# Performance work log

Measured on AMD Instinct MI355X. Metric: run time of the kernel, lower is better.

The kernel has to match this reference:

```python
"""Hybrid diffusion / flow-matching backbone block over latent tokens with an un-noised context prefix.

Inputs:
  x      (BATCH, SEQ, D_MODEL)      noisy latent tokens (flattened GRID_W-wide latent grid)
  c      (BATCH, D_MODEL)           per-sample conditioning vector (timestep + pooled condition)
  ctx    (BATCH, CTX_LEN, D_MODEL)  context token sequence (prefix of the same trunk)
  c_ctx  (D_MODEL,)                 learned constant conditioning vector for context tokens
  + per-layer parameters (stacked over layers / over layers of the same mixer type)
Output:
  (BATCH, SEQ, D_MODEL) latent stream after DEPTH interleaved layers and a final RMSNorm.

Layer i uses token mixer (i mod 2): 0 = differential attention (dense, 2-D axial rotary),
1 = windowed grouped-query attention (+-128 tokens, learned per-head sink, banded blocks).
Each mixer branch is Mamba-style widened: the single combined input projection also emits
a SiLU gate path that multiplies the branch output before the output projection.
"""
import math
import jax, jax.numpy as jnp
from jax import lax

D_MODEL = 1024
BATCH = 32
SEQ = 2048
DEPTH = 2

GRID_W = 64
CTX_LEN = 256
HEAD_DIM = 64
A_HEADS = D_MODEL // (2 * HEAD_DIM)
A_WIDTH = A_HEADS * 2 * HEAD_DIM
A_IN_WIDTH = 4 * A_WIDTH
B_HEADS = D_MODEL // HEAD_DIM
B_KV_HEADS = 4
B_GROUP = B_HEADS // B_KV_HEADS
B_WIDTH = B_HEADS * HEAD_DIM
B_KV_WIDTH = B_KV_HEADS * HEAD_DIM
B_IN_WIDTH = 2 * B_WIDTH + 2 * B_KV_WIDTH
MIX_WIDTH = A_WIDTH
WINDOW = 128
Q_BLOCK = 128
BAND = Q_BLOCK + 2 * WINDOW
ROPE_THETA = 10000.0
NORM_EPS = 1e-6
SUBLN_EPS = 1e-5
NEG_INF = -1e30
ATTN_SCALE = HEAD_DIM ** -0.5
N_A_LAYERS = (DEPTH + 1) // 2
N_B_LAYERS = DEPTH // 2


def rms_norm(x, g, eps=NORM_EPS):
    x32 = x.astype(jnp.float32)
    y = x32 * lax.rsqrt(jnp.mean(x32 * x32, axis=-1, keepdims=True) + eps)
    return (y * g.astype(jnp.float32)).astype(x.dtype)


def modulate(h, shift, scale):
    return h * (1.0 + scale) + shift


def axial_angles(rows, rot_dim=HEAD_DIM):
    '''Rotary angles for row = t // GRID_W and col = t % GRID_W; half of rot_dim per axis.
    Returns two arrays of shape (rows*GRID_W, rot_dim // 4).'''
    row = jnp.repeat(jnp.arange(rows, dtype=jnp.int32), GRID_W).astype(jnp.float32)
    col = jnp.tile(jnp.arange(GRID_W, dtype=jnp.int32), rows).astype(jnp.float32)
    axis_dim = rot_dim // 2
    inv_freq = ROPE_THETA ** (-jnp.arange(0, axis_dim, 2, dtype=jnp.float32) / axis_dim)
    return row[:, None] * inv_freq, col[:, None] * inv_freq


def rope_1d(x, ang):
    ang = ang.reshape(ang.shape[:1] + (1,) * (x.ndim - 3) + ang.shape[1:])
    cos, sin = jnp.cos(ang), jnp.sin(ang)
    x1, x2 = jnp.split(x.astype(jnp.float32), 2, axis=-1)
    return jnp.concatenate([x1 * cos - x2 * sin, x2 * cos + x1 * sin], axis=-1).astype(x.dtype)


def rope_axial(x, ang_r, ang_c):
    xr, xc = jnp.split(x, 2, axis=-1)
    return jnp.concatenate([rope_1d(xr, ang_r), rope_1d(xc, ang_c)], axis=-1)


def diff_attention_mixer(hx, hc, w_in, lq1, lk1, lq2, lk2, subln_g, layer_idx, with_ctx_out, ang_r, ang_c):
    '''Differential attention: softmax(Q1K1) - lambda * softmax(Q2K2) weights V.
    Latent queries: one softmax over [all context keys, all latent keys]; context queries: context keys only.'''
    B, S, _ = hx.shape
    nblk = S // Q_BLOCK
    lam_init = 0.8 - 0.6 * math.exp(-0.3 * layer_idx)
    f32 = jnp.float32
    lam = (jnp.exp(jnp.sum(lq1.astype(f32) * lk1.astype(f32)))
           - jnp.exp(jnp.sum(lq2.astype(f32) * lk2.astype(f32))) + lam_init)

    def split(p):
        q, k, v, g = jnp.split(p, [A_WIDTH, 2 * A_WIDTH, 3 * A_WIDTH], axis=-1)
        lead = p.shape[:2]
        return (q.reshape(lead + (A_HEADS, 2, HEAD_DIM)),
                k.reshape(lead + (A_HEADS, 2, HEAD_DIM)),
                v.reshape(lead + (A_HEADS, 2 * HEAD_DIM)), g)

    qx, kx, vx, gx = split(hx @ w_in)
    qc, kc, vc, gc = split(hc @ w_in)
    qx = rope_axial(qx, ang_r, ang_c)
    kx = rope_axial(kx, ang_r, ang_c)
    k_all = jnp.concatenate([kc, kx], axis=1)
    v_all = jnp.concatenate([vc, vx], axis=1)

    def attend(qb, keys, vals):
        s = jnp.einsum('bqhmd,bkhmd->bhmqk', qb, keys).astype(f32) * ATTN_SCALE
        p = jax.nn.softmax(s, axis=-1)
        a = p[:, :, 0] - lam * p[:, :, 1]
        return jnp.einsum('bhqk,bkhe->bqhe', a.astype(vals.dtype), vals)

    q_blocks = qx.reshape(B, nblk, Q_BLOCK, A_HEADS, 2, HEAD_DIM).swapaxes(0, 1)
    ox = lax.map(lambda qb: attend(qb, k_all, v_all), q_blocks)
    ox = ox.swapaxes(0, 1).reshape(B, S, A_HEADS, 2 * HEAD_DIM)

    def finish(o, g):
        o = rms_norm(o, subln_g, SUBLN_EPS) * (1.0 - lam_init)
        return o.reshape(o.shape[:2] + (A_WIDTH,)) * jax.nn.silu(g)

    out_x = finish(ox, gx)
    out_c = finish(attend(qc, kc, vc), gc) if with_ctx_out else None
    return out_x, out_c


def window_gqa_mixer(hx, hc, w_in, sink, with_ctx_out, ang_r, ang_c):
    '''Windowed grouped-query attention with a learned per-head sink logit.
    Latent queries: one softmax over [all context keys, latent keys within +-WINDOW, sink];
    context queries: [all context keys, sink].'''
    B, S, _ = hx.shape
    nblk = S // Q_BLOCK
    f32 = jnp.float32

    def split(p):
        q, k, v, g = jnp.split(p, [B_WIDTH, B_WIDTH + B_KV_WIDTH, B_WIDTH + 2 * B_KV_WIDTH], axis=-1)
        lead = p.shape[:2]
        return (q.reshape(lead + (B_KV_HEADS, B_GROUP, HEAD_DIM)),
                k.reshape(lead + (B_KV_HEADS, HEAD_DIM)),
                v.reshape(lead + (B_KV_HEADS, HEAD_DIM)), g)

    qx, kx, vx, gx = split(hx @ w_in)
    qc, kc, vc, gc = split(hc @ w_in)
    qx = rope_axial(qx, ang_r, ang_c)
    kx = rope_axial(kx, ang_r, ang_c)
    n_ctx = kc.shape[1]
    sink_f = sink.astype(f32).reshape(B_KV_HEADS, B_GROUP)[None, :, :, None, None]

    def sink_softmax(s):
        sb = jnp.broadcast_to(sink_f, s.shape[:-1] + (1,))
        return jax.nn.softmax(jnp.concatenate([s, sb], axis=-1), axis=-1)[..., :-1]

    pad = ((0, 0), (WINDOW, WINDOW), (0, 0), (0, 0))
    kp = jnp.pad(kx, pad)
    vp = jnp.pad(vx, pad)
    q_blocks = qx.reshape(B, nblk, Q_BLOCK, B_KV_HEADS, B_GROUP, HEAD_DIM).swapaxes(0, 1)

    def block(args):
        qb, i = args
        start = i * Q_BLOCK
        kb = lax.dynamic_slice_in_dim(kp, start, BAND, axis=1)
        vb = lax.dynamic_slice_in_dim(vp, start, BAND, axis=1)
        qpos = start + jnp.arange(Q_BLOCK)
        kpos = start - WINDOW + jnp.arange(BAND)
        mask = ((jnp.abs(qpos[:, None] - kpos[None, :]) <= WINDOW)
                & (kpos >= 0)[None, :] & (kpos < S)[None, :])
        s_band = jnp.einsum('bqhgd,bjhd->bhgqj', qb, kb).astype(f32) * ATTN_SCALE
        s_band = jnp.where(mask, s_band, NEG_INF)
        s_ctx = jnp.einsum('bqhgd,bjhd->bhgqj', qb, kc).astype(f32) * ATTN_SCALE
        p = sink_softmax(jnp.concatenate([s_ctx, s_band], axis=-1)).astype(vb.dtype)
        return (jnp.einsum('bhgqj,bjhd->bqhgd', p[..., :n_ctx], vc)
                + jnp.einsum('bhgqj,bjhd->bqhgd', p[..., n_ctx:], vb))

    ox = lax.map(block, (q_blocks, jnp.arange(nblk)))
    out_x = ox.swapaxes(0, 1).reshape(B, S, B_WIDTH) * jax.nn.silu(gx)
    out_c = None
    if with_ctx_out:
        s = jnp.einsum('bqhgd,bjhd->bhgqj', qc, kc).astype(f32) * ATTN_SCALE
        p = sink_softmax(s).astype(vc.dtype)
        oc = jnp.einsum('bhgqj,bjhd->bqhgd', p, vc)
        out_c = oc.reshape(oc.shape[:2] + (B_WIDTH,)) * jax.nn.silu(gc)
    return out_x, out_c


def setup_inputs(seed: int = 0) -> dict:
    key = jax.random.key(seed)
    ks = jax.random.split(key, 17)
    nrm = jax.random.normal
    f32 = jnp.float32
    return {
        'x': nrm(ks[0], (BATCH, SEQ, D_MODEL), f32),
        'c': nrm(ks[1], (BATCH, D_MODEL), f32),
        'ctx': nrm(ks[2], (BATCH, CTX_LEN, D_MODEL), f32),
        'c_ctx': nrm(ks[3], (D_MODEL,), f32),
        'w_mod': nrm(ks[4], (DEPTH, D_MODEL, 3 * D_MODEL), f32) * D_MODEL ** -0.5,
        'b_mod': 0.01 * nrm(ks[5], (DEPTH, 3 * D_MODEL), f32),
        'norm_g': 1.0 + 0.02 * nrm(ks[6], (DEPTH, D_MODEL), f32),
        'w_o': nrm(ks[7], (DEPTH, MIX_WIDTH, D_MODEL), f32) * MIX_WIDTH ** -0.5,
        'a_w_in': nrm(ks[8], (N_A_LAYERS, D_MODEL, A_IN_WIDTH), f32) * D_MODEL ** -0.5,
        'a_lambda_q1': 0.1 * nrm(ks[9], (N_A_LAYERS, HEAD_DIM), f32),
        'a_lambda_k1': 0.1 * nrm(ks[10], (N_A_LAYERS, HEAD_DIM), f32),
        'a_lambda_q2': 0.1 * nrm(ks[11], (N_A_LAYERS, HEAD_DIM), f32),
        'a_lambda_k2': 0.1 * nrm(ks[12], (N_A_LAYERS, HEAD_DIM), f32),
        'a_subln_g': 1.0 + 0.02 * nrm(ks[13], (N_A_LAYERS, 2 * HEAD_DIM), f32),
        'b_w_in': nrm(ks[14], (N_B_LAYERS, D_MODEL, B_IN_WIDTH), f32) * D_MODEL ** -0.5,
        'b_sink': 0.5 * nrm(ks[15], (N_B_LAYERS, B_HEADS), f32),
        'final_g': 1.0 + 0.02 * nrm(ks[16], (D_MODEL,), f32),
    }


def reference(x, c, ctx, c_ctx, w_mod, b_mod, norm_g, w_o, a_w_in, a_lambda_q1, a_lambda_k1,
              a_lambda_q2, a_lambda_k2, a_subln_g, b_w_in, b_sink, final_g):
    n_tokens = x.shape[1]
    rows = n_tokens // GRID_W
    ang_r, ang_c = axial_angles(rows)
    sc = jax.nn.silu(c)
    sctx = jax.nn.silu(c_ctx)
    for i in range(DEPTH):
        last = i == DEPTH - 1
        shift_x, scale_x, gate_x = jnp.split(sc @ w_mod[i] + b_mod[i], 3, axis=-1)
        shift_c, scale_c, gate_c = jnp.split(sctx @ w_mod[i] + b_mod[i], 3, axis=-1)
        hx = modulate(rms_norm(x, norm_g[i]), shift_x[:, None], scale_x[:, None])
        hc = modulate(rms_norm(ctx, norm_g[i]), shift_c, scale_c)
        j = i // 2
        if i % 2 == 0:
            ox, oc = diff_attention_mixer(hx, hc, a_w_in[j], a_lambda_q1[j], a_lambda_k1[j],
                                          a_lambda_q2[j], a_lambda_k2[j], a_subln_g[j], i,
                                          not last, ang_r, ang_c)
        else:
            ox, oc = window_gqa_mixer(hx, hc, b_w_in[j], b_sink[j], not last, ang_r, ang_c)
        x = x + gate_x[:, None] * (ox @ w_o[i])
        if not last:
            ctx = ctx + gate_c * (oc @ w_o[i])
    return rms_norm(x, final_g)
```

## Files before the change

### kernel.hip

```cpp
#include <hip/hip_runtime.h>
#include <hip/hip_cooperative_groups.h>
#include <cstdio>
#include <cstdint>
namespace cg = cooperative_groups;
namespace pg8 {
#define PG8_LAS __attribute__((address_space(3)))
typedef unsigned short bf16_t;
typedef short bf16x8 __attribute__((ext_vector_type(8)));
typedef float f32x4 __attribute__((ext_vector_type(4)));
typedef unsigned u32x4 __attribute__((ext_vector_type(4)));
constexpr int BM = 256, BK = 64, HALF = 128, HTB = HALF * BK * 2  , STAGE_BYTES = 8 * HTB, NXCD = 8, WGM = 8;

__host__ __device__ __forceinline__ int lds_byte(int r, int c) { const int st = (r >> 4) * 2 + (c >> 5), rr = r & 15, cc = c & 31, ob = rr * 64 + cc * 2; return st * 1024 + (ob ^ (((ob >> 9) & 1) << 5)); }
__host__ __device__ __forceinline__ void stage_rc(int b, int& R, int& C) { const int st = b / 1024, sb = b % 1024, swz = sb ^ (((sb >> 9) & 1) << 5); R = (st >> 1) * 16 + swz / 64; C = (st & 1) * 32 + (swz % 64) / 2; }
__host__ __device__ __forceinline__ int perm32(int rho) { const int n = rho >> 4, i = rho & 15; return 8 * (i >> 2) + 4 * n + (i & 3); }

struct Unit { int pm, pn; };
struct Gemm { const bf16_t* A; const bf16_t* Bt; int M, N, K; };

struct StaticOrder {
    int nM, nN, nwg, G, c;
    __host__ __device__ void init(int M, int N, int G_, int c_) { nM = M / BM; nN = N / BM; nwg = nM * nN; G = G_; c = c_; }
    __host__ __device__ bool next(int i, Unit& u) const {
        const long L = (long)i * G + c; if (L >= nwg) return false;
// ... 146 lines not shown
typedef short s16x4 __attribute__((ext_vector_type(4)));
typedef float f32x4 __attribute__((ext_vector_type(4)));
typedef float f32x16 __attribute__((ext_vector_type(16)));
typedef unsigned u32x4 __attribute__((ext_vector_type(4)));
typedef unsigned u32x2 __attribute__((ext_vector_type(2)));
typedef float f32x2_t __attribute__((ext_vector_type(2)));
typedef __bf16 bf16x2_t __attribute__((ext_vector_type(2)));

constexpr size_t MiB = 1u << 20;
constexpr size_t WS_PAR = 0;
constexpr size_t WS_COS = 4096, WS_SIN = WS_COS + 2048 * 32 * 4;
constexpr size_t WS_MODX = 1 * MiB;
constexpr size_t WS_MODC = 2 * MiB;
constexpr size_t WS_WA = 4 * MiB;
constexpr size_t WS_WB = 12 * MiB;
constexpr size_t WS_WO = 18 * MiB;
constexpr size_t WS_CTX1 = 32 * MiB;
constexpr size_t WS_H = 64 * MiB;
constexpr size_t WS_AO = 208 * MiB;
constexpr size_t WS_QKV = 352 * MiB;
constexpr size_t WS_END = 928 * MiB;

constexpr int LDS_BYTES = 147456;
constexpr int NWAVES = 8;

__device__ __forceinline__ unsigned f2bf(float f) { unsigned u = __builtin_bit_cast(unsigned, f); return (u + 0x7fffu + ((u >> 16) & 1u)) >> 16; }
__device__ __forceinline__ unsigned pk2(float lo, float hi) { f32x2_t v = {lo, hi}; bf16x2_t b = __builtin_convertvector(v, bf16x2_t); return __builtin_bit_cast(unsigned, b); }
__device__ __forceinline__ float bf2f(unsigned short h) { return __builtin_bit_cast(float, (unsigned)h << 16); }
__device__ __forceinline__ float wave_sum(float v) {
#pragma unroll
    for (int o = 1; o < 64; o <<= 1) v += __shfl_xor(v, o);
    return v;
}
__device__ __forceinline__ float fast_exp2(float x) { return __builtin_amdgcn_exp2f(x); }
__device__ __forceinline__ float silu_f(float g) { return g * __builtin_amdgcn_rcpf(1.0f + fast_exp2(-g * LOG2E)); }

struct EpiIn {
    static constexpr bool PERM = true, AFTER_DRAIN = false;
    bf16* O; int ldc; int row_off, col_off; int rope_end, q_end, n_lat; const float* cosT; const float* sinT;
    __device__ __forceinline__ void operator()(const pg8::f32x4 (&acc)[2][2][4][2], const pg8::Unit& u, int wr, int wc, int fr, int fq) const {
        const int colt = col_off + u.pn * 256;
        const bool rope = colt < rope_end;
        const float sc = colt < q_end ? QSCALE : 1.0f;
        const int row0 = row_off + u.pm * 256 + wr * 64 + fr;
        const int col0 = colt + wc * 32 + 8 * fq;
        const bool lat = (row_off + u.pm * 256) < n_lat;
        const float sgn = fq < 2 ? -1.0f : 1.0f;
        const int tabc = (wc & 1) * 16 + 8 * (fq & 1);
#pragma unroll
        for (int ai = 0; ai < 2; ++ai)
#pragma unroll
            for (int m = 0; m < 4; ++m) {
                const int row = row0 + ai * 128 + m * 16;
                bf16* rowp = O + (size_t)row * ldc + col0;
                f32x4 c0 = {1.f, 1.f, 1.f, 1.f}, c1 = c0, s0 = {0.f, 0.f, 0.f, 0.f}, s1 = s0;
                const bool dorope = rope && lat;
                if (dorope) {
                    const int t = row & (SEQ - 1);
                    c0 = *(const f32x4*)(cosT + t * 32 + tabc); c1 = *(const f32x4*)(cosT + t * 32 + tabc + 4);
                    s0 = *(const f32x4*)(sinT + t * 32 + tabc) * sgn; s1 = *(const f32x4*)(sinT + t * 32 + tabc + 4) * sgn;
                }
#pragma unroll
                for (int bj = 0; bj < 2; ++bj) {
                    f32x4 v0 = acc[ai][bj][m][0], v1 = acc[ai][bj][m][1];
                    if (dorope) {
                        f32x4 p0, p1;
#pragma unroll
                        for (int e = 0; e < 4; ++e) { p0[e] = __shfl_xor(v0[e], 32); p1[e] = __shfl_xor(v1[e], 32); }
                        v0 = v0 * c0 + p0 * s0; v1 = v1 * c1 + p1 * s1;
                    }
                    v0 = v0 * sc; v1 = v1 * sc;
                    u32x4 w; w.x = pk2(v0[0], v0[1]); w.y = pk2(v0[2], v0[3]); w.z = pk2(v1[0], v1[1]); w.w = pk2(v1[2], v1[3]);
                    *(u32x4*)(rowp + bj * 128) = w;
                }
            }
    }
};
struct EpiOut {
    static constexpr bool PERM = false, AFTER_DRAIN = false;
    const float* base_lat; const float* base_ctx; float* out_lat; float* out_ctx; const float* gate_lat; const float* gate_ctx; int n_lat;
    __device__ __forceinline__ void operator()(const pg8::f32x4 (&acc)[2][2][4][2], const pg8::Unit& u, int wr, int wc, int fr, int fq) const {
        const int rowt = u.pm * 256;
        const bool lat = rowt < n_lat;
        const float* g = lat ? gate_lat + (size_t)(rowt >> 11) * 3072 : gate_ctx;
        const float* bs = lat ? base_lat + (size_t)rowt * DM : base_ctx + (size_t)(rowt - n_lat) * DM;
        float* op = lat ? out_lat + (size_t)rowt * DM : out_ctx + (size_t)(rowt - n_lat) * DM;
        const int col0 = u.pn * 256 + wc * 32 + 4 * fq;
        f32x4 gv[2][2];
#pragma unroll
        for (int bj = 0; bj < 2; ++bj)
#pragma unroll
            for (int n = 0; n < 2; ++n) gv[bj][n] = *(const f32x4*)(g + col0 + bj * 128 + n * 16);
#pragma unroll
        for (int ai = 0; ai < 2; ++ai)
#pragma unroll
            for (int m = 0; m < 4; ++m) {
                const size_t off = (size_t)(wr * 64 + fr + ai * 128 + m * 16) * DM + col0;
#pragma unroll
                for (int bj = 0; bj < 2; ++bj)
#pragma unroll
                    for (int n = 0; n < 2; ++n) {
                        const f32x4 b4 = *(const f32x4*)(bs + off + bj * 128 + n * 16);
                        *(f32x4*)(op + off + bj * 128 + n * 16) = b4 + gv[bj][n] * acc[ai][bj][m][n];
                    }
            }
    }
};

__device__ __forceinline__ unsigned off_b(unsigned row, unsigned ch) { return 256u * row + 16u * (ch ^ (((row & 3u) << 2) | ((row >> 2) & 3u))); }
__device__ __forceinline__ int crow(int r, int hi) { return (r & 3) + 8 * (r >> 2) + 4 * hi; }
__device__ __forceinline__ s16x4 tr_read(const LAS unsigned char* p) { return __builtin_bit_cast(s16x4, __builtin_amdgcn_ds_read_tr16_b64_v4i16((LAS s16x4*)p)); }

__device__ __forceinline__ void qk_tile(f32x16& s0, f32x16& s1, const LAS unsigned char* img, const unsigned (&koff)[4], const bf16x8 (&qf)[4]) {
    s0 = f32x16{}; s1 = f32x16{};
#pragma unroll
    for (int d0 = 0; d0 < 4; ++d0) {
        const bf16x8 a0 = *(const LAS bf16x8*)(img + koff[d0]);
        const bf16x8 a1 = *(const LAS bf16x8*)(img + koff[d0] + 8192);
        s0 = __builtin_amdgcn_mfma_f32_32x32x16_bf16(a0, qf[d0], s0, 0, 0, 0);
        s1 = __builtin_amdgcn_mfma_f32_32x32x16_bf16(a1, qf[d0], s1, 0, 0, 0);
    }
}
__device__ __forceinline__ float softmax_tile(f32x16& s0, f32x16& s1, float& m, float& l, bf16x8 (&pw)[4]) {
    float tmax = fmaxf(s0[0], s1[0]);
#pragma unroll
    for (int r = 1; r < 16; ++r) tmax = fmaxf(tmax, fmaxf(s0[r], s1[r]));
    tmax = fmaxf(tmax, __shfl_xor(tmax, 32));
    const float mnew = fmaxf(m, tmax);
    const float alpha = fast_exp2(m - mnew);
    m = mnew;
    float ps = 0.f;
#pragma unroll
    for (int r = 0; r < 16; ++r) { s0[r] = fast_exp2(s0[r] - mnew); s1[r] = fast_exp2(s1[r] - mnew); ps += s0[r] + s1[r]; }
    l = l * alpha + ps;
#pragma unroll
    for (int c = 0; c < 4; ++c) {
        u32x4 w;
        if (c < 2) { const int b = 8 * (c & 1); w.x = pk2(s0[b], s0[b + 1]); w.y = pk2(s0[b + 2], s0[b + 3]); w.z = pk2(s0[b + 4], s0[b + 5]); w.w = pk2(s0[b + 6], s0[b + 7]); }
        else       { const int b = 8 * (c & 1); w.x = pk2(s1[b], s1[b + 1]); w.y = pk2(s1[b + 2], s1[b + 3]); w.z = pk2(s1[b + 4], s1[b + 5]); w.w = pk2(s1[b + 6], s1[b + 7]); }
        pw[c] = __builtin_bit_cast(bf16x8, w);
    }
    return alpha;
}
template <int NDB>
__device__ __forceinline__ void pv_tile(f32x16 (&o)[NDB], const LAS unsigned char* vimg, const unsigned (&vb)[2][NDB], const bf16x8 (&pw)[4]) {
#pragma unroll
    for (int db = 0; db < NDB; ++db)
#pragma unroll
        for (int c = 0; c < 4; ++c) {
            const s16x4 lo = tr_read(vimg + vb[0][db] + 4096 * c);
            const s16x4 hi = tr_read(vimg + vb[1][db] + 4096 * c);
            const bf16x8 a = (bf16x8){lo[0], lo[1], lo[2], lo[3], hi[0], hi[1], hi[2], hi[3]};
            o[db] = __builtin_amdgcn_mfma_f32_32x32x16_bf16(a, pw[c], o[db], 0, 0, 0);
        }
}
template <int NDB>
__device__ __forceinline__ void make_vb(unsigned (&vb)[2][NDB], int lane, int chbase) {
    const unsigned hi = lane >> 5, blk = (lane >> 4) & 1, q4 = (lane & 15) >> 2, p = lane & 3;
#pragma unroll
    for (int t = 0; t < 2; ++t)
#pragma unroll
        for (int db = 0; db < NDB; ++db)
            vb[t][db] = off_b(8 * t + 4 * hi + q4, chbase + 4 * db + 2 * blk + (p >> 1)) + 8 * (p & 1);
}

__device__ __forceinline__ void diff_attn_unit(LAS unsigned char* lds, const bf16* __restrict__ QKV, bf16* __restrict__ AO, int rowq0, int ctx_row0, int lat_row0, int T, int h,
                                               float lam, const float* __restrict__ subln_g) {
    const int tid = threadIdx.x, lane = tid & 63, wid = __builtin_amdgcn_readfirstlane(tid >> 6), r32 = lane & 31, hi = lane >> 5;
    const int map = wid >> 2, qg = wid & 3;
    const int qrow = rowq0 + qg * 32 + r32;
    bf16x8 qf[4];
    {
        const bf16* qp = QKV + (size_t)qrow * NA + h * 128 + map * 64 + hi * 8;
#pragma unroll
        for (int d0 = 0; d0 < 4; ++d0) qf[d0] = *(const bf16x8*)(qp + d0 * 16);
    }
    unsigned koff[4];
    {
        const unsigned kx = ((r32 & 3) << 2) | ((r32 >> 2) & 3);
#pragma unroll
        for (int d0 = 0; d0 < 4; ++d0) koff[d0] = 256u * r32 + 16u * ((unsigned)(8 * map + 2 * d0 + hi) ^ kx);
    }
    unsigned vb[2][4]; make_vb<4>(vb, lane, 0);
    const int srow = tid >> 4, sch = tid & 15;
    const unsigned sdst0 = off_b(srow, sch), sdst1 = off_b(srow + 32, sch);
    const bf16* kcol = QKV + 1024 + h * 128 + sch * 8;
    const bf16* vcol = QKV + 2048 + h * 128 + sch * 8;
    u32x4 kr0, kr1, vr0, vr1;
#define DA_LOAD(t) do { const size_t kr_ = (size_t)(((t) < 4 ? ctx_row0 + (t) * 64 : lat_row0 + ((t) - 4) * 64) + srow) * NA; \
        kr0 = *(const u32x4*)(kcol + kr_); kr1 = *(const u32x4*)(kcol + kr_ + (size_t)32 * NA); vr0 = *(const u32x4*)(vcol + kr_); vr1 = *(const u32x4*)(vcol + kr_ + (size_t)32 * NA); } while (0)
#define DA_STORE(st) do { LAS unsigned char* b_ = lds + (st) * 32768; *(LAS u32x4*)(b_ + sdst0) = kr0; *(LAS u32x4*)(b_ + sdst1) = kr1; \
        *(LAS u32x4*)(b_ + 16384 + sdst0) = vr0; *(LAS u32x4*)(b_ + 16384 + sdst1) = vr1; } while (0)
    f32x16 o[4]; o[0] = f32x16{}; o[1] = f32x16{}; o[2] = f32x16{}; o[3] = f32x16{};
    float m = -1e30f, l = 0.f;
    DA_LOAD(0); DA_STORE(0); __syncthreads();
    for (int t = 0; t < T; ++t) {
        const bool more = t + 1 < T;
        if (more) DA_LOAD(t + 1);
        const LAS unsigned char* img = lds + (t & 1) * 32768;
        f32x16 s0, s1; bf16x8 pw[4];
        qk_tile(s0, s1, img, koff, qf);
        const float alpha = softmax_tile(s0, s1, m, l, pw);
        if (__any(alpha != 1.0f)) {
#pragma unroll
            for (int db = 0; db < 4; ++db) o[db] = o[db] * alpha;
        }
        pv_tile<4>(o, img + 16384, vb, pw);
        if (more) DA_STORE((t + 1) & 1);
        __syncthreads();
    }
#undef DA_LOAD
#undef DA_STORE
    l += __shfl_xor(l, 32);
    LAS float* X = (LAS float*)(lds + qg * 17408);
    if (map == 1) {
        const float inv = lam / l;
#pragma unroll
        for (int db = 0; db < 4; ++db)
#pragma unroll
            for (int r = 0; r < 16; ++r) X[(db * 16 + r) * 64 + lane] = o[db][r] * inv;
    }
    __syncthreads();
    if (map == 0) {
        const float inv = 1.0f / l;
        float ss = 0.f;
#pragma unroll
        for (int db = 0; db < 4; ++db)
#pragma unroll
            for (int r = 0; r < 16; ++r) { const float v = o[db][r] * inv - X[(db * 16 + r) * 64 + lane]; o[db][r] = v; ss += v * v; }
        ss += __shfl_xor(ss, 32);
        const float rstd = __builtin_amdgcn_rsqf(ss * (1.0f / 128.0f) + 1e-5f) * 0.8f;
        asm volatile("s_waitcnt lgkmcnt(0)" ::: "memory");
#pragma unroll
        for (int db = 0; db < 4; ++db)
#pragma unroll
            for (int k = 0; k < 4; ++k) {
                f32x4 y; y[0] = o[db][4 * k] * rstd; y[1] = o[db][4 * k + 1] * rstd; y[2] = o[db][4 * k + 2] * rstd; y[3] = o[db][4 * k + 3] * rstd;
                *(LAS f32x4*)(X + r32 * 132 + 32 * db + 8 * k + 4 * hi) = y;
            }
        asm volatile("s_waitcnt lgkmcnt(0)" ::: "memory");
        const int dc = 8 * (lane & 15);
        const f32x4 sg0 = *(const f32x4*)(subln_g + dc), sg1 = *(const f32x4*)(subln_g + dc + 4);
        const int rbase = rowq0 + qg * 32;
#pragma unroll 2
        for (int i = 0; i < 8; ++i) {
            const int rr = 4 * i + (lane >> 4);
            const f32x4 y0 = *(const LAS f32x4*)(X + rr * 132 + dc), y1 = *(const LAS f32x4*)(X + rr * 132 + dc + 4);
            const u32x4 g4 = *(const u32x4*)(QKV + (size_t)(rbase + rr) * NA + 3072 + h * 128 + dc);
            float gf[8];
            gf[0] = __builtin_bit_cast(float, g4.x << 16); gf[1] = __builtin_bit_cast(float, g4.x & 0xffff0000u);
            gf[2] = __builtin_bit_cast(float, g4.y << 16); gf[3] = __builtin_bit_cast(float, g4.y & 0xffff0000u);
            gf[4] = __builtin_bit_cast(float, g4.z << 16); gf[5] = __builtin_bit_cast(float, g4.z & 0xffff0000u);
            gf[6] = __builtin_bit_cast(float, g4.w << 16); gf[7] = __builtin_bit_cast(float, g4.w & 0xffff0000u);
            u32x4 w;
            w.x = pk2(y0[0] * sg0[0] * silu_f(gf[0]), y0[1] * sg0[1] * silu_f(gf[1]));
            w.y = pk2(y0[2] * sg0[2] * silu_f(gf[2]), y0[3] * sg0[3] * silu_f(gf[3]));
            w.z = pk2(y1[0] * sg1[0] * silu_f(gf[4]), y1[1] * sg1[1] * silu_f(gf[5]));
            w.w = pk2(y1[2] * sg1[2] * silu_f(gf[6]), y1[3] * sg1[3] * silu_f(gf[7]));
            *(u32x4*)(AO + (size_t)(rbase + rr) * DM + h * 128 + dc) = w;
        }
    }
    __syncthreads();
}

__device__ __forceinline__ void win_attn_unit(LAS unsigned char* lds, const bf16* __restrict__ QKV, bf16* __restrict__ AO, int b, int kvh, int qb, const float* __restrict__ sink) {
    const int tid = threadIdx.x, lane = tid & 63, wid = __builtin_amdgcn_readfirstlane(tid >> 6), r32 = lane & 31, hi = lane >> 5;
    const int g = wid & 3, rg = wid >> 2, head = kvh * 4 + g;
    const int qpos = qb * 64 + rg * 32 + r32;
    const int qrow = b * SEQ + qpos;
    bf16x8 qf[4];
    {
        const bf16* qp = QKV + (size_t)qrow * NBW + head * 64 + hi * 8;
#pragma unroll
        for (int d0 = 0; d0 < 4; ++d0) qf[d0] = *(const bf16x8*)(qp + d0 * 16);
    }
    unsigned koff[4];
    {
        const unsigned kx = ((r32 & 3) << 2) | ((r32 >> 2) & 3);
#pragma unroll
        for (int d0 = 0; d0 < 4; ++d0) koff[d0] = 256u * r32 + 16u * ((unsigned)(2 * d0 + hi) ^ kx);
    }
    unsigned vb[2][2]; make_vb<2>(vb, lane, 8);
    const int srow = tid >> 4, sch = tid & 15;
    const unsigned sdst0 = off_b(srow, sch), sdst1 = off_b(srow + 32, sch);
    const bf16* scol = QKV + (sch < 8 ? 1024 + kvh * 64 + sch * 8 : 1280 + kvh * 64 + (sch - 8) * 8);
    const int kt_lo = qb - 2 < 0 ? 0 : qb - 2, kt_hi = qb + 2 > 31 ? 31 : qb + 2;
    const int T = 4 + (kt_hi - kt_lo + 1);
    const int ctx_row0 = NLAT + b * CTXL, lat_row0 = b * SEQ;
    u32x4 r0, r1;
#define WA_LOAD(t) do { const size_t kr_ = (size_t)(((t) < 4 ? ctx_row0 + (t) * 64 : lat_row0 + (kt_lo + (t) - 4) * 64) + srow) * NBW; \
        r0 = *(const u32x4*)(scol + kr_); r1 = *(const u32x4*)(scol + kr_ + (size_t)32 * NBW); } while (0)
#define WA_STORE(st) do { LAS unsigned char* b_ = lds + (st) * 16384; *(LAS u32x4*)(b_ + sdst0) = r0; *(LAS u32x4*)(b_ + sdst1) = r1; } while (0)
    f32x16 o[2]; o[0] = f32x16{}; o[1] = f32x16{};
    float m = -1e30f, l = 0.f;
    WA_LOAD(0); WA_STORE(0); __syncthreads();
    for (int t = 0; t < T; ++t) {
        const bool more = t + 1 < T;
        if (more) WA_LOAD(t + 1);
        const LAS unsigned char* img = lds + (t & 1) * 16384;
        f32x16 s0, s1; bf16x8 pw[4];
        qk_tile(s0, s1, img, koff, qf);
        if (t >= 4) {
            const int kt = kt_lo + t - 4;
            if (kt == qb - 2 || kt == qb + 2) {
                const int kbase = kt * 64 - qpos;
#pragma unroll
                for (int r = 0; r < 16; ++r) {
                    const int d0_ = kbase + crow(r, hi), d1_ = d0_ + 32;
                    if (d0_ > 128 || d0_ < -128) s0[r] = -1e30f;
                    if (d1_ > 128 || d1_ < -128) s1[r] = -1e30f;
                }
            }
        }
        const float alpha = softmax_tile(s0, s1, m, l, pw);
        if (__any(alpha != 1.0f)) { o[0] = o[0] * alpha; o[1] = o[1] * alpha; }
        pv_tile<2>(o, img, vb, pw);
        if (more) WA_STORE((t + 1) & 1);
        __syncthreads();
    }
#undef WA_LOAD
#undef WA_STORE
    l += __shfl_xor(l, 32);
    l += fast_exp2(sink[head] * LOG2E - m);
    const float inv = 1.0f / l;
    const bf16* gp = QKV + (size_t)qrow * NBW + 1536 + head * 64 + 4 * hi;
    bf16* op = AO + (size_t)qrow * DM + head * 64 + 4 * hi;
#pragma unroll
    for (int db = 0; db < 2; ++db)
#pragma unroll
        for (int k = 0; k < 4; ++k) {
            const int d = 32 * db + 8 * k;
            const u32x2 g2 = *(const u32x2*)(gp + d);
            const float g0 = __builtin_bit_cast(float, g2.x << 16), g1 = __builtin_bit_cast(float, g2.x & 0xffff0000u);
            const float g2f = __builtin_bit_cast(float, g2.y << 16), g3 = __builtin_bit_cast(float, g2.y & 0xffff0000u);
            const float y0 = o[db][4 * k + 0] * inv * silu_f(g0), y1 = o[db][4 * k + 1] * inv * silu_f(g1);
            const float y2 = o[db][4 * k + 2] * inv * silu_f(g2f), y3 = o[db][4 * k + 3] * inv * silu_f(g3);
            u32x2 w; w.x = pk2(y0, y1); w.y = pk2(y2, y3);
            *(u32x2*)(op + d) = w;
        }
}

__device__ __forceinline__ void transpose_item(const float* __restrict__ W, int K, int N, bf16* __restrict__ WT, LAS float* scr, int item, int lane) {
    const int nblk = N / 32, kb = item / nblk, nb = item % nblk, k0 = 64 * kb, n0 = 32 * nb;
#pragma unroll 8
    for (int i = 0; i < 32; ++i) { const int kk = 2 * i + (lane >> 5); scr[kk * 33 + (lane & 31)] = W[(size_t)(k0 + kk) * N + n0 + (lane & 31)]; }
    asm volatile("s_waitcnt lgkmcnt(0)" ::: "memory");
    const int c = lane & 7;
#pragma unroll
    for (int j = 0; j < 4; ++j) { const int n = (lane >> 3) + 8 * j; const LAS float* s = scr + (8 * c) * 33 + n;
        u32x4 o; o.x = pk2(s[0 * 33], s[1 * 33]); o.y = pk2(s[2 * 33], s[3 * 33]); o.z = pk2(s[4 * 33], s[5 * 33]); o.w = pk2(s[6 * 33], s[7 * 33]);
        *(u32x4*)(WT + (size_t)(n0 + n) * K + k0 + 8 * c) = o; }
    asm volatile("s_waitcnt lgkmcnt(0)" ::: "memory");
}
__device__ __forceinline__ void norm_mod_pass(const float* __restrict__ xlat, const float* __restrict__ xctx, const float* __restrict__ g, const float* __restrict__ modx,
                                              const float* __restrict__ modc, bf16* __restrict__ H, int gw, int ngw, int lane) {
    for (int mrow = gw; mrow < MTOT; mrow += ngw) {
        const bool lat = mrow < NLAT;
        const float* src = lat ? xlat + (size_t)mrow * DM : xctx + (size_t)(mrow - NLAT) * DM;
        const float* mod = lat ? modx + (size_t)(mrow >> 11) * 3072 : modc;
        f32x4 v[4]; float ss = 0.f;
#pragma unroll
        for (int j = 0; j < 4; ++j) { v[j] = *(const f32x4*)(src + 4 * (lane + 64 * j)); ss += (v[j][0] * v[j][0] + v[j][1] * v[j][1]) + (v[j][2] * v[j][2] + v[j][3] * v[j][3]); }
        const float rstd = 1.0f / sqrtf(wave_sum(ss) * (1.0f / DM) + 1e-6f);
#pragma unroll
        for (int j = 0; j < 4; ++j) {
            const int col = 4 * (lane + 64 * j);
            const f32x4 gg = *(const f32x4*)(g + col), sh = *(const f32x4*)(mod + col), sc = *(const f32x4*)(mod + 1024 + col);
            const f32x4 hh = v[j] * rstd * gg * (sc + 1.0f) + sh;
            u32x2 w; w.x = pk2(hh[0], hh[1]); w.y = pk2(hh[2], hh[3]);
            *(u32x2*)(H + (size_t)mrow * DM + col) = w;
        }
    }
}
__device__ __forceinline__ void final_norm_pass(float* __restrict__ xo, const float* __restrict__ g, int gw, int ngw, int lane) {
    for (int mrow = gw; mrow < NLAT; mrow += ngw) {
        float* src = xo + (size_t)mrow * DM;
        f32x4 v[4]; float ss = 0.f;
#pragma unroll
        for (int j = 0; j < 4; ++j) { v[j] = *(const f32x4*)(src + 4 * (lane + 64 * j)); ss += (v[j][0] * v[j][0] + v[j][1] * v[j][1]) + (v[j][2] * v[j][2] + v[j][3] * v[j][3]); }
        const float rstd = 1.0f / sqrtf(wave_sum(ss) * (1.0f / DM) + 1e-6f);
#pragma unroll
        for (int j = 0; j < 4; ++j) { const int col = 4 * (lane + 64 * j); const f32x4 gg = *(const f32x4*)(g + col); *(f32x4*)(src + col) = v[j] * rstd * gg; }
    }
}

struct Args {
    const float *x, *c, *ctx, *c_ctx, *w_mod, *b_mod, *norm_g, *w_o, *a_w_in, *lq1, *lk1, *lq2, *lk2, *subln_g, *b_w_in, *b_sink, *final_g;
    float* out; unsigned char* ws; int ph_lo, ph_hi;
};

__global__ void __launch_bounds__(NWAVES * 64, 2) fwd_kernel(Args a) {
    extern __shared__ __attribute__((aligned(16))) unsigned char lds_raw[];
    LAS unsigned char* lds = (LAS unsigned char*)lds_raw;
    cg::grid_group grid = cg::this_grid();
    const int tid = threadIdx.x, lane = tid & 63, wave = __builtin_amdgcn_readfirstlane(tid >> 6);
    const int G = gridDim.x, bx = blockIdx.x;
    const int vcu = (G % 8 == 0) ? (bx % 8) * (G / 8) + bx / 8 : bx;
    const int gw = vcu * NWAVES + wave, ngw = G * NWAVES;
    unsigned char* ws = a.ws;
    float* par = (float*)(ws + WS_PAR);
    float* cosT = (float*)(ws + WS_COS); float* sinT = (float*)(ws + WS_SIN);
    float* modx = (float*)(ws + WS_MODX); float* modc = (float*)(ws + WS_MODC);
    bf16* WA = (bf16*)(ws + WS_WA); bf16* WB = (bf16*)(ws + WS_WB); bf16* WO = (bf16*)(ws + WS_WO);
    float* CTX1 = (float*)(ws + WS_CTX1);
    bf16* H = (bf16*)(ws + WS_H); bf16* AO = (bf16*)(ws + WS_AO); bf16* QKV = (bf16*)(ws + WS_QKV);
    const int lo = a.ph_lo, hi_ph = a.ph_hi;
#ifndef PHMASK
#define PHMASK 0x3ff
#endif
#define IN(k) (((PHMASK >> (k)) & 1) && lo <= (k) && (k) < hi_ph)
#define SEAM(k) do { if (IN(k) && IN((k) + 1)) grid.sync(); } while (0)

    if (IN(0)) {
        if (bx < 96) {
            LAS float* S = (LAS float*)lds;
            for (int idx = tid; idx < 33 * 1024; idx += NWAVES * 64) { const float v = idx < 32 * 1024 ? a.c[idx] : a.c_ctx[idx - 32 * 1024]; S[idx] = silu_f(v); }
            __syncthreads();
            const int li = bx / 48, n0 = (bx % 48) * 64;
            float acc[33];
#pragma unroll
            for (int r = 0; r < 33; ++r) acc[r] = 0.f;
            const float* w = a.w_mod + (size_t)li * 1024 * 3072 + n0 + lane;
            for (int kk = 0; kk < 128; kk += 4) {
                const int k = wave * 128 + kk;
                const float w0 = w[(size_t)k * 3072], w1 = w[(size_t)(k + 1) * 3072], w2 = w[(size_t)(k + 2) * 3072], w3 = w[(size_t)(k + 3) * 3072];
#pragma unroll
                for (int r = 0; r < 33; ++r) { const f32x4 s = *(const LAS f32x4*)(S + r * 1024 + k); acc[r] += (s[0] * w0 + s[1] * w1) + (s[2] * w2 + s[3] * w3); }
            }
            __syncthreads();
            LAS float* red = (LAS float*)lds;
#pragma unroll
            for (int r = 0; r < 33; ++r) red[(wave * 33 + r) * 64 + lane] = acc[r];
            __syncthreads();
            for (int idx = tid; idx < 33 * 64; idx += NWAVES * 64) {
                const int r = idx >> 6, l = idx & 63; float s = 0.f;
#pragma unroll
                for (int w8 = 0; w8 < 8; ++w8) s += red[(w8 * 33 + r) * 64 + l];
                s += a.b_mod[li * 3072 + n0 + l];
                if (r < 32) modx[(size_t)(li * 32 + r) * 3072 + n0 + l] = s; else modc[li * 3072 + n0 + l] = s;
            }
            __syncthreads();
        }
        {
            LAS float* scr = (LAS float*)(lds + wave * 16384);
            constexpr int I_A = 16 * (NA / 32), I_B = 16 * (NBW / 32), I_O = 16 * (DM / 32);
            constexpr int NITEMS = I_A + I_B + 2 * I_O;
            for (int it = gw; it < NITEMS; it += ngw) {
                int r = it;
                if (r < I_A) { transpose_item(a.a_w_in, DM, NA, WA, scr, r, lane); continue; } r -= I_A;
                if (r < I_B) { transpose_item(a.b_w_in, DM, NBW, WB, scr, r, lane); continue; } r -= I_B;
                if (r < I_O) { transpose_item(a.w_o, DM, DM, WO, scr, r, lane); continue; } r -= I_O;
                transpose_item(a.w_o + (size_t)DM * DM, DM, DM, WO + (size_t)DM * DM, scr, r, lane);
            }
        }
        for (int idx = gw * 64 + lane; idx < 2048 * 32; idx += ngw * 64) {
            const int t = idx >> 5, j = idx & 31, i = j & 15;
            const float pos = (float)(j < 16 ? (t >> 6) : (t & 63));
            const float invf = exp2f(-(float)i * (13.287712379549449f / 16.0f));
            const float ang = pos * invf;
            cosT[idx] = __cosf(ang); sinT[idx] = __sinf(ang);
        }
        if (bx == G - 1 && wave == 0) {
            const float p1 = wave_sum(a.lq1[lane] * a.lk1[lane]), p2 = wave_sum(a.lq2[lane] * a.lk2[lane]);
            if (lane == 0) par[0] = expf(p1) - expf(p2) + 0.2f;
        }
    }
    SEAM(0);
    if (IN(1)) norm_mod_pass(a.x, a.ctx, a.norm_g, modx, modc, H, gw, ngw, lane);
    SEAM(1);
    if (IN(2)) {
        pg8::Gemm g{H, WA, MTOT, NA, DM}; pg8::StaticOrder S; S.init(MTOT, NA, G, bx);
        EpiIn E{QKV, NA, 0, 0, 2048, 1024, NLAT, cosT, sinT};
        pg8::gemm_phase<EpiIn, pg8::StaticOrder, PG8_ALIGN, PG8_SP2>(lds, g, S, E);
    }
    SEAM(2);
    if (IN(3)) {
        const float lam = par[0];
        for (int L = vcu; L < 4096; L += G) {
            const int i = L >> 8, v = L & 255, xq = v >> 5, j = v & 31;
            const int pair = 32 * xq + 2 * i + (j >> 4), qb = j & 15, b = pair >> 3, h = pair & 7;
            diff_attn_unit(lds, QKV, AO, b * SEQ + qb * 128, NLAT + b * CTXL, b * SEQ, 36, h, lam, a.subln_g);
        }
        for (int L = vcu; L < 512; L += G) {
            const int pair = L >> 1, qb = L & 1, b = pair >> 3, h = pair & 7;
            diff_attn_unit(lds, QKV, AO, NLAT + b * CTXL + qb * 128, NLAT + b * CTXL, 0, 4, h, lam, a.subln_g);
        }
    }
    SEAM(3);
    if (IN(4)) {
        pg8::Gemm g{AO, WO, MTOT, DM, DM}; pg8::StaticOrder S; S.init(MTOT, DM, G, bx);
        EpiOut E{a.x, a.ctx, a.out, CTX1, modx + 2048, modc + 2048, NLAT};
        pg8::gemm_phase<EpiOut, pg8::StaticOrder, PG8_ALIGN, PG8_SP2>(lds, g, S, E);
    }
    SEAM(4);
    if (IN(5)) norm_mod_pass(a.out, CTX1, a.norm_g + DM, modx + 32 * 3072, modc + 3072, H, gw, ngw, lane);
    SEAM(5);
    if (IN(6)) {
        {
            pg8::Gemm g{H, WB, NLAT, NBW, DM}; pg8::StaticOrder S; S.init(NLAT, NBW, G, bx);
            EpiIn E{QKV, NBW, 0, 0, 1280, 1024, NLAT, cosT, sinT};
            pg8::gemm_phase<EpiIn, pg8::StaticOrder, PG8_ALIGN, PG8_SP2>(lds, g, S, E);
        }
        {
            pg8::Gemm g{H + (size_t)NLAT * DM, WB + (size_t)1024 * DM, NCTX, 512, DM}; pg8::StaticOrder S; S.init(NCTX, 512, G, bx);
            EpiIn E{QKV, NBW, NLAT, 1024, 1280, 1024, NLAT, cosT, sinT};
            pg8::gemm_phase<EpiIn, pg8::StaticOrder, PG8_ALIGN, PG8_SP2>(lds, g, S, E);
        }
    }
    SEAM(6);
    if (IN(7)) {
        for (int L = vcu; L < 4096; L += G) {
            const int i = L >> 8, v = L & 255, pair = v >> 1, qb = (v & 1) * 16 + i, b = pair >> 2, kvh = pair & 3;
            win_attn_unit(lds, QKV, AO, b, kvh, qb, a.b_sink);
        }
    }
    SEAM(7);
    if (IN(8)) {
        pg8::Gemm g{AO, WO + (size_t)DM * DM, NLAT, DM, DM}; pg8::StaticOrder S; S.init(NLAT, DM, G, bx);
        EpiOut E{a.out, a.out, a.out, a.out, modx + 32 * 3072 + 2048, modc + 3072 + 2048, NLAT};
        pg8::gemm_phase<EpiOut, pg8::StaticOrder, PG8_ALIGN, PG8_SP2>(lds, g, S, E);
    }
    SEAM(8);
    if (IN(9)) final_norm_pass(a.out, a.final_g, gw, ngw, lane);
#undef IN
#undef SEAM
}

#ifndef MK_PER_PHASE
#define MK_PER_PHASE 0
#endif
extern "C" void kernel_launch(void* const* d_in, const int* in_sizes, int n_in, void* d_out, int out_size, void* d_ws, size_t ws_size, hipStream_t stream) {
    static int grid = 0;
    if (grid == 0) {
        if (n_in != 17 || in_sizes[0] != NLAT * DM || out_size != NLAT * DM || ws_size < WS_END) {
            fprintf(stderr, "kernel_launch: unexpected shapes: n_in %d in0 %d out %d ws %zu\n", n_in, n_in > 0 ? in_sizes[0] : -1, out_size, ws_size); grid = -1; return; }
        int dev = 0, cus = 0, per_cu = 0;
        hipGetDevice(&dev);
        hipDeviceGetAttribute(&cus, hipDeviceAttributeMultiprocessorCount, dev);
        if (hipFuncSetAttribute((const void*)fwd_kernel, hipFuncAttributeMaxDynamicSharedMemorySize, LDS_BYTES) != hipSuccess) { fprintf(stderr, "kernel_launch: hipFuncSetAttribute failed\n"); grid = -1; return; }
        if (hipOccupancyMaxActiveBlocksPerMultiprocessor(&per_cu, (const void*)fwd_kernel, NWAVES * 64, LDS_BYTES) != hipSuccess || per_cu < 1) { fprintf(stderr, "kernel_launch: occupancy query says %d blocks per CU\n", per_cu); per_cu = 1; }
        (void)hipGetLastError();
        grid = cus * (per_cu > 1 ? 1 : per_cu);
    }
    if (grid < 0) return;
    Args a{};
    const float** f = (const float**)&a;
    for (int i = 0; i < 17; ++i) f[i] = (const float*)d_in[i];
    a.out = (float*)d_out; a.ws = (unsigned char*)d_ws;
#if MK_PER_PHASE
    for (int p = 0; p < 10; ++p) { a.ph_lo = p; a.ph_hi = p + 1; void* args[] = {&a};
        hipError_t e = hipLaunchCooperativeKernel((const void*)fwd_kernel, dim3(grid), dim3(NWAVES * 64), args, LDS_BYTES, stream);
        if (e != hipSuccess) { fprintf(stderr, "launch failed: %s\n", hipGetErrorString(e)); break; } }
#else
    a.ph_lo = 0; a.ph_hi = 10;
    void* args[] = {&a};
    hipError_t e = hipLaunchCooperativeKernel((const void*)fwd_kernel, dim3(grid), dim3(NWAVES * 64), args, LDS_BYTES, stream);
    if (e != hipSuccess) fprintf(stderr, "cooperative launch failed: %s (grid %d)\n", hipGetErrorString(e), grid);
#endif
}
```

Baseline: 3.785 ms.

## Stagger diff-attention map waves to overlap softmax with PV and deepen KV prefetch

Restructures the differential-attention inner loop so the two maps' waves are offset by a half step. One group runs QK/softmax while the other runs the PV MFMAs, with explicit barriers and a two-tile-ahead register prefetch of K/V. The map-1 partial result is written to a separate LDS region inside the last iteration, which removes the trailing block barrier. It also adds a sched_barrier in pv_tile and probe-only launch variants. The cost is extra barriers per tile, more LDS use, and higher register pressure.

Result: no change. 3.766 ms (-0.5%).

```diff
diff --git a/kernel.hip b/kernel.hip
--- a/kernel.hip
+++ b/kernel.hip
@@ -322,6 +322,7 @@
             const s16x4 hi = tr_read(vimg + vb[1][db] + 4096 * c);
             const bf16x8 a = (bf16x8){lo[0], lo[1], lo[2], lo[3], hi[0], hi[1], hi[2], hi[3]};
             o[db] = __builtin_amdgcn_mfma_f32_32x32x16_bf16(a, pw[c], o[db], 0, 0, 0);
+            if (c == 3) __builtin_amdgcn_sched_barrier(0);
         }
 }
 template <int NDB>
@@ -334,8 +335,10 @@
             vb[t][db] = off_b(8 * t + 4 * hi + q4, chbase + 4 * db + 2 * blk + (p >> 1)) + 8 * (p & 1);
 }
 
-__device__ __forceinline__ void diff_attn_unit(LAS unsigned char* lds, const bf16* __restrict__ QKV, bf16* __restrict__ AO, int rowq0, int ctx_row0, int lat_row0, int T, int h,
+template <int VAR>
+__device__ __forceinline__ void diff_attn_unit(LAS unsigned char* lds, const bf16* __restrict__ QKV, bf16* __restrict__ AO, int rowq0, int ctx_row0, int lat_row0, int T_in, int h,
                                                float lam, const float* __restrict__ subln_g) {
+    int T = T_in; asm volatile("" : "+s"(T));
     const int tid = threadIdx.x, lane = tid & 63, wid = __builtin_amdgcn_readfirstlane(tid >> 6), r32 = lane & 31, hi = lane >> 5;
     const int map = wid >> 2, qg = wid & 3;
     const int qrow = rowq0 + qg * 32 + r32;
@@ -363,34 +366,49 @@
         *(LAS u32x4*)(b_ + 16384 + sdst0) = vr0; *(LAS u32x4*)(b_ + 16384 + sdst1) = vr1; } while (0)
     f32x16 o[4]; o[0] = f32x16{}; o[1] = f32x16{}; o[2] = f32x16{}; o[3] = f32x16{};
     float m = -1e30f, l = 0.f;
-    DA_LOAD(0); DA_STORE(0); __syncthreads();
-    for (int t = 0; t < T; ++t) {
-        const bool more = t + 1 < T;
-        if (more) DA_LOAD(t + 1);
-        const LAS unsigned char* img = lds + (t & 1) * 32768;
-        f32x16 s0, s1; bf16x8 pw[4];
-        qk_tile(s0, s1, img, koff, qf);
-        const float alpha = softmax_tile(s0, s1, m, l, pw);
-        if (__any(alpha != 1.0f)) {
-#pragma unroll
-            for (int db = 0; db < 4; ++db) o[db] = o[db] * alpha;
-        }
-        pv_tile<4>(o, img + 16384, vb, pw);
-        if (more) DA_STORE((t + 1) & 1);
-        __syncthreads();
+    bf16x8 pw[4];
+#define DA_BAR() do { asm volatile("s_waitcnt lgkmcnt(0)" ::: "memory"); __builtin_amdgcn_s_barrier(); asm volatile("" ::: "memory"); } while (0)
+#define DA_STEP_A(img) do { f32x16 s0, s1; qk_tile(s0, s1, (img), koff, qf); const float alpha = softmax_tile(s0, s1, m, l, pw); \
+        if (__any(alpha != 1.0f)) { o[0] = o[0] * alpha; o[1] = o[1] * alpha; o[2] = o[2] * alpha; o[3] = o[3] * alpha; } } while (0)
+#define DA_FEED(t) do { if ((t) + 1 < T) { DA_STORE(((t) + 1) & 1); if ((t) + 2 < T) DA_LOAD((t) + 2); } } while (0)
+    LAS float* X = (LAS float*)(lds + 65536 + qg * 17408);
+    DA_LOAD(0); DA_STORE(0); if (T > 1) DA_LOAD(1);
+    DA_BAR();
+    if (map == 0) {
+        for (int t = 0; t < T; ++t) {
+            const LAS unsigned char* img = lds + (t & 1) * 32768;
+            DA_STEP_A(img);
+            DA_BAR();
+            DA_FEED(t);
+            pv_tile<4>(o, img + 16384, vb, pw);
+            DA_BAR();
+        }
+        l += __shfl_xor(l, 32);
+        DA_BAR();
+    } else {
+        DA_BAR();
+        for (int t = 0; t < T; ++t) {
+            const LAS unsigned char* img = lds + (t & 1) * 32768;
+            DA_FEED(t);
+            DA_STEP_A(img);
+            DA_BAR();
+            pv_tile<4>(o, img + 16384, vb, pw);
+            if (t == T - 1) {
+                l += __shfl_xor(l, 32);
+                const float inv = lam / l;
+#pragma unroll
+                for (int db = 0; db < 4; ++db)
+#pragma unroll
+                    for (int r = 0; r < 16; ++r) X[(db * 16 + r) * 64 + lane] = o[db][r] * inv;
+            }
+            DA_BAR();
+        }
     }
 #undef DA_LOAD
 #undef DA_STORE
-    l += __shfl_xor(l, 32);
-    LAS float* X = (LAS float*)(lds + qg * 17408);
-    if (map == 1) {
-        const float inv = lam / l;
-#pragma unroll
-        for (int db = 0; db < 4; ++db)
-#pragma unroll
-            for (int r = 0; r < 16; ++r) X[(db * 16 + r) * 64 + lane] = o[db][r] * inv;
-    }
-    __syncthreads();
+#undef DA_BAR
+#undef DA_STEP_A
+#undef DA_FEED
     if (map == 0) {
         const float inv = 1.0f / l;
         float ss = 0.f;
@@ -430,7 +448,6 @@
             *(u32x4*)(AO + (size_t)(rbase + rr) * DM + h * 128 + dc) = w;
         }
     }
-    __syncthreads();
 }
 
 __device__ __forceinline__ void win_attn_unit(LAS unsigned char* lds, const bf16* __restrict__ QKV, bf16* __restrict__ AO, int b, int kvh, int qb, const float* __restrict__ sink) {
@@ -556,7 +573,7 @@
 
 struct Args {
     const float *x, *c, *ctx, *c_ctx, *w_mod, *b_mod, *norm_g, *w_o, *a_w_in, *lq1, *lk1, *lq2, *lk2, *subln_g, *b_w_in, *b_sink, *final_g;
-    float* out; unsigned char* ws; int ph_lo, ph_hi;
+    float* out; unsigned char* ws; int ph_lo, ph_hi, var, pad;
 };
 
 __global__ void __launch_bounds__(NWAVES * 64, 2) fwd_kernel(Args a) {
@@ -644,17 +661,21 @@
         pg8::gemm_phase<EpiIn, pg8::StaticOrder, PG8_ALIGN, PG8_SP2>(lds, g, S, E);
     }
     SEAM(2);
+#define P3_BODY(VAR, DST) do { const float lam = par[0]; \
+        for (int L = vcu; L < 4096; L += G) { \
+            const int i = L >> 8, v = L & 255, xq = v >> 5, j = v & 31; \
+            const int pair = 32 * xq + 2 * i + (j >> 4), qb = j & 15, b = pair >> 3, h = pair & 7; \
+            diff_attn_unit<VAR>(lds, QKV, DST, b * SEQ + qb * 128, NLAT + b * CTXL, b * SEQ, 36, h, lam, a.subln_g); \
+        } \
+        for (int L = vcu; L < 512; L += G) { \
+            const int pair = L >> 1, qb = L & 1, b = pair >> 3, h = pair & 7; \
+            diff_attn_unit<VAR>(lds, QKV, DST, NLAT + b * CTXL + qb * 128, NLAT + b * CTXL, 0, 4, h, lam, a.subln_g); \
+        } } while (0)
     if (IN(3)) {
-        const float lam = par[0];
-        for (int L = vcu; L < 4096; L += G) {
-            const int i = L >> 8, v = L & 255, xq = v >> 5, j = v & 31;
-            const int pair = 32 * xq + 2 * i + (j >> 4), qb = j & 15, b = pair >> 3, h = pair & 7;
-            diff_attn_unit(lds, QKV, AO, b * SEQ + qb * 128, NLAT + b * CTXL, b * SEQ, 36, h, lam, a.subln_g);
-        }
-        for (int L = vcu; L < 512; L += G) {
-            const int pair = L >> 1, qb = L & 1, b = pair >> 3, h = pair & 7;
-            diff_attn_unit(lds, QKV, AO, NLAT + b * CTXL + qb * 128, NLAT + b * CTXL, 0, 4, h, lam, a.subln_g);
-        }
+#if defined(PROBE_VAR)
+        if (a.var != 0) P3_BODY(PROBE_VAR, H); else
+#endif
+        P3_BODY(0, AO);
     }
     SEAM(3);
     if (IN(4)) {
@@ -717,7 +738,15 @@
     const float** f = (const float**)&a;
     for (int i = 0; i < 17; ++i) f[i] = (const float*)d_in[i];
     a.out = (float*)d_out; a.ws = (unsigned char*)d_ws;
-#if MK_PER_PHASE
+#if defined(PROBE_VAR)
+    for (int p = 0; p < 3; ++p) { a.ph_lo = p == 0 ? 0 : (p == 1 ? 3 : 4); a.ph_hi = p == 2 ? 10 : 4; a.var = (p == 1); void* args[] = {&a};
+        hipError_t e = hipLaunchCooperativeKernel((const void*)fwd_kernel, dim3(grid), dim3(NWAVES * 64), args, LDS_BYTES, stream);
+        if (e != hipSuccess) { fprintf(stderr, "launch failed: %s\n", hipGetErrorString(e)); break; } }
+#elif defined(PROBE_DUP)
+    for (int p = 0; p < 2; ++p) { a.ph_lo = p ? PROBE_DUP : 0; a.ph_hi = p ? 10 : PROBE_DUP + 1; void* args[] = {&a};
+        hipError_t e = hipLaunchCooperativeKernel((const void*)fwd_kernel, dim3(grid), dim3(NWAVES * 64), args, LDS_BYTES, stream);
+        if (e != hipSuccess) { fprintf(stderr, "launch failed: %s\n", hipGetErrorString(e)); break; } }
+#elif MK_PER_PHASE
     for (int p = 0; p < 10; ++p) { a.ph_lo = p; a.ph_hi = p + 1; void* args[] = {&a};
         hipError_t e = hipLaunchCooperativeKernel((const void*)fwd_kernel, dim3(grid), dim3(NWAVES * 64), args, LDS_BYTES, stream);
         if (e != hipSuccess) { fprintf(stderr, "launch failed: %s\n", hipGetErrorString(e)); break; } }
```
